# Optimization experiments

Measured on AMD Instinct MI355X. Metric: run time of the kernel, lower is better.

## Reference

```python
import math
import jax, jax.numpy as jnp
from jax import lax


D_MODEL = 2048
BATCH = 4
SEQ = 4096
DEPTH = 4

GRID_W = 64
CTX_LEN = 256
N_MIXERS = 3
N_RG_LAYERS = (DEPTH + N_MIXERS - 1) // N_MIXERS
N_RW_LAYERS = (DEPTH + N_MIXERS - 2) // N_MIXERS
N_RET_LAYERS = DEPTH // N_MIXERS
DEEPNORM_ALPHA = (2 * DEPTH) ** 0.25
DEEPNORM_BETA = (8 * DEPTH) ** -0.25
LN_EPS = 1e-5

D_RNN = D_MODEL
RG_BLOCKS = 8
RG_BLOCK = D_RNN // RG_BLOCKS
CONV_W = 4
RG_C = 8.0

RW_HEAD = 64
RW_HEADS = D_MODEL // RW_HEAD
RW_DECAY_LORA = 96
RW_ICL_LORA = 96
RW_GATE_LORA = 256
RW_DECAY_SCALE = math.exp(-0.5)
RW_GN_EPS = 64e-5

RET_HEADS = 8
RET_DK = D_MODEL // RET_HEADS
RET_DV = 2 * RET_DK
RET_CHUNK = 128
RET_QK = RET_HEADS * RET_DK
RET_V = RET_HEADS * RET_DV
RET_IN = 2 * RET_QK + 3 * RET_V

N_KEYS = 128
N_EXPERTS = N_KEYS * N_KEYS
PEER_HEADS = 8
PEER_DKEY = 256
PEER_DHALF = PEER_DKEY // 2
PEER_TOPK = 16
PEER_BLOCK = 128


def layer_norm(x, g, b):
    xf = x.astype(jnp.float32)
    mu = jnp.mean(xf, -1, keepdims=True)
    var = jnp.mean(jnp.square(xf - mu), -1, keepdims=True)
    return ((xf - mu) * lax.rsqrt(var + LN_EPS)).astype(x.dtype) * g + b


def head_norm(y, eps):
    yf = y.astype(jnp.float32)
    mu = jnp.mean(yf, -1, keepdims=True)
    var = jnp.mean(jnp.square(yf - mu), -1, keepdims=True)
    return ((yf - mu) * lax.rsqrt(var + eps)).astype(y.dtype)


def l2_normalize(t):
    tf = t.astype(jnp.float32)
    return (tf * lax.rsqrt(jnp.sum(tf * tf, -1, keepdims=True) + 1e-12)).astype(t.dtype)


def adaln_mod(cvec, w, b):
    return jnp.split(jax.nn.silu(cvec) @ w + b, 6, axis=-1)


def modulate(x, shift, scale):
    return x * (1.0 + scale) + shift


def q_shift(x):
    Bn, L, D = x.shape
    rows = L // GRID_W
    g = x.reshape(Bn, rows, GRID_W, D)
    q = D // 4
    left = jnp.pad(g[:, :, :-1, :q], ((0, 0), (0, 0), (1, 0), (0, 0)))
    right = jnp.pad(g[:, :, 1:, q:2 * q], ((0, 0), (0, 0), (0, 1), (0, 0)))
    up = jnp.pad(g[:, :-1, :, 2 * q:3 * q], ((0, 0), (1, 0), (0, 0), (0, 0)))
    down = jnp.pad(g[:, 1:, :, 3 * q:], ((0, 0), (0, 1), (0, 0), (0, 0)))
    return jnp.concatenate([left, right, up, down], -1).reshape(Bn, L, D)


def seq_shift(x):
    h = x.shape[-1] // 2
    prev = jnp.pad(x[:, :-1, :h], ((0, 0), (1, 0), (0, 0)))
    nxt = jnp.pad(x[:, 1:, h:], ((0, 0), (0, 1), (0, 0)))
    return jnp.concatenate([prev, nxt], -1)


def depthwise_conv_centred(x, w, b):
    L = x.shape[1]
    xp = jnp.pad(x, ((0, 0), (CONV_W // 2, CONV_W - 1 - CONV_W // 2), (0, 0)))
    return sum(xp[:, j:j + L] * w[j] for j in range(CONV_W)) + b


def linear_scan(a, b, h0, reverse):
    def op(l, r):
        return (l[0] * r[0], r[0] * l[1] + r[1])
    A, h = lax.associative_scan(op, (a, b), axis=1, reverse=reverse)
    return h if h0 is None else h + A * h0[:, None, :]


def rglru_coeffs(xc, gate_w, gate_b, lam):
    Bn, L, _ = xc.shape
    xb = xc.reshape(Bn, L, RG_BLOCKS, RG_BLOCK)
    pre = jnp.einsum('blnk,gnkj->gblnj', xb, gate_w).reshape(2, Bn, L, D_RNN) + gate_b[:, None, None, :]
    r_gate = jax.nn.sigmoid(pre[0])
    i_gate = jax.nn.sigmoid(pre[1])
    log_a = -RG_C * r_gate * jax.nn.softplus(-lam)
    a = jnp.exp(log_a)
    b = jnp.sqrt(-jnp.expm1(2.0 * log_a)) * (i_gate * xc)
    return a, b


def rglru_mixer(h_ctx, h_lat, w_in, conv_w, conv_b, gate_w, gate_b, lam, w_out, ctx_out):
    u_l = h_lat @ w_in
    xc_l = depthwise_conv_centred(u_l[..., D_RNN:], conv_w, conv_b)
    u_c = h_ctx @ (w_in if ctx_out else w_in[:, D_RNN:])
    xc_c = depthwise_conv_centred(u_c[..., -D_RNN:], conv_w, conv_b)
    rec_c, rec_l = [], []
    for d, rev in enumerate((False, True)):
        a_c, b_c = rglru_coeffs(xc_c, gate_w[d], gate_b[d], lam[d])
        h_c = linear_scan(a_c, b_c, None, rev)
        a_l, b_l = rglru_coeffs(xc_l, gate_w[d], gate_b[d], lam[d])
        rec_l.append(linear_scan(a_l, b_l, h_c[:, 0] if rev else h_c[:, -1], rev))
        rec_c.append(h_c)
    y_l = (jax.nn.gelu(u_l[..., :D_RNN]) * (rec_l[0] + rec_l[1])) @ w_out
    y_c = (jax.nn.gelu(u_c[..., :D_RNN]) * (rec_c[0] + rec_c[1])) @ w_out if ctx_out else None
    return y_c, y_l


def rw_heads(t):
    return t.reshape(t.shape[:-1] + (RW_HEADS, RW_HEAD))


def rwkv7_scan(r, v, kk, w, k, a, S0, reverse):
    def step(S, inp):
        r_t, v_t, kk_t, w_t, k_t, a_t = inp
        S = (S * w_t[:, :, None, :]
             - jnp.einsum('bhvk,bhk->bhv', S, kk_t)[..., None] * (kk_t * a_t)[:, :, None, :]
             + v_t[..., None] * k_t[:, :, None, :])
        return S, jnp.einsum('bhvk,bhk->bhv', S, r_t)
    xs = tuple(jnp.moveaxis(t, 1, 0) for t in (r, v, kk, w, k, a))
    S_end, y = lax.scan(step, S0, xs, reverse=reverse)
    return S_end, jnp.moveaxis(y, 0, 1)


def rwkv7_mixer(h_ctx, h_lat, mu, w_rkv, w_o, dec0, dec1, dec2, icl0, icl1, icl2,
                g1, g2, k_k, k_a, r_k, gn_g, gn_b, ctx_out):
    def project(h, shifted):
        xx = shifted - h
        mix = lambda m: h + xx * mu[m]
        r = mix(0) @ w_rkv[0]
        k = mix(1) @ w_rkv[1]
        v = mix(2) @ w_rkv[2]
        xw, xa = mix(3), mix(4)
        kk = l2_normalize(rw_heads(k * k_k))
        dirs = []
        for d in range(2):
            w = jnp.exp(-RW_DECAY_SCALE * jax.nn.sigmoid(dec0[d] + jnp.tanh(xw @ dec1[d]) @ dec2[d]))
            a = jax.nn.sigmoid(icl0[d] + (xa @ icl1[d]) @ icl2[d])
            kd = k * (1.0 + (a - 1.0) * k_a)
            dirs.append((rw_heads(w), rw_heads(kd), rw_heads(a)))
        return rw_heads(r), rw_heads(v), kk, dirs, h, xx

    def finish(p, ys):
        r, v, kk, dirs, h, xx = p
        Bn, L = r.shape[:2]
        y = head_norm(ys[0] + ys[1], RW_GN_EPS).reshape(Bn, L, D_MODEL) * gn_g + gn_b
        bonus = sum(jnp.sum(r * kd * r_k, -1, keepdims=True) * v for (_, kd, _) in dirs)
        g = jax.nn.sigmoid((h + xx * mu[5]) @ g1) @ g2
        return ((y + bonus.reshape(Bn, L, D_MODEL)) * g) @ w_o

    pc = project(h_ctx, seq_shift(h_ctx))
    pl = project(h_lat, q_shift(h_lat))
    S0 = jnp.zeros((h_lat.shape[0], RW_HEADS, RW_HEAD, RW_HEAD), h_lat.dtype)
    ys_c, ys_l = [], []
    for d, rev in enumerate((False, True)):
        S_ctx, yc = rwkv7_scan(pc[0], pc[1], pc[2], *pc[3][d], S0, rev)
        _, yl = rwkv7_scan(pl[0], pl[1], pl[2], *pl[3][d], S_ctx, rev)
        ys_c.append(yc)
        ys_l.append(yl)
    y_l = finish(pl, ys_l)
    y_c = finish(pc, ys_c) if ctx_out else None
    return y_c, y_l


def rotary(t, pos):
    half = t.shape[-1] // 2
    theta = 1.0 / (10000.0 ** jnp.linspace(0.0, 1.0, half, dtype=jnp.float32))
    ang = pos[:, None] * theta[None, :]
    cos = jnp.cos(ang)[None, :, None, :]
    sin = jnp.sin(ang)[None, :, None, :]
    t1 = t[..., :half].astype(jnp.float32)
    t2 = t[..., half:].astype(jnp.float32)
    return jnp.concatenate([t1 * cos - t2 * sin, t1 * sin + t2 * cos], -1).astype(t.dtype)


def retention_chunkwise(q, k, v, R0, log_gamma):
    Bn, H, L, _ = q.shape
    n_chunks = L // RET_CHUNK
    dt = q.dtype
    pos = jnp.arange(RET_CHUNK, dtype=jnp.float32)
    diff = pos[:, None] - pos[None, :]
    decay_mask = jnp.where(diff >= 0, jnp.exp(jnp.maximum(diff, 0.0) * log_gamma[:, None, None]), 0.0).astype(dt)
    xi = jnp.exp((pos + 1.0) * log_gamma[:, None]).astype(dt)[..., None]
    zeta = jnp.exp((RET_CHUNK - 1.0 - pos) * log_gamma[:, None]).astype(dt)[..., None]
    chunk_decay = jnp.exp(RET_CHUNK * log_gamma).astype(dt)[:, None, None]

    def chunks(t):
        return jnp.moveaxis(t.reshape(Bn, H, n_chunks, RET_CHUNK, t.shape[-1]), 2, 0)

    def step(R, qkv):
        qc, kc, vc = qkv
        scores = jnp.einsum('bhid,bhjd->bhij', qc, kc) * decay_mask
        o = jnp.einsum('bhij,bhje->bhie', scores, vc) + jnp.einsum('bhid,bhde->bhie', qc * xi, R)
        R = R * chunk_decay + jnp.einsum('bhjd,bhje->bhde', kc * zeta, vc)
        return R, o

    R, o = lax.scan(step, R0, (chunks(q), chunks(k), chunks(v)))
    return R, jnp.moveaxis(o, 0, 2).reshape(Bn, H, L, RET_DV)


def retention_mixer(h_ctx, h_lat, w_in, w_out, ctx_out):
    log_gamma = jnp.log1p(-jnp.exp2(-5.0 - jnp.arange(RET_HEADS, dtype=jnp.float32)))

    def split_heads(u, pos0):
        Bn, L, _ = u.shape
        pos = pos0 + jnp.arange(L, dtype=jnp.float32)
        q = rotary(u[..., :RET_QK].reshape(Bn, L, RET_HEADS, RET_DK), pos)
        k = rotary(u[..., RET_QK:2 * RET_QK].reshape(Bn, L, RET_HEADS, RET_DK), pos) * RET_DK ** -0.5
        v = u[..., 2 * RET_QK:2 * RET_QK + RET_V].reshape(Bn, L, RET_HEADS, RET_DV)
        return tuple(jnp.swapaxes(t, 1, 2) for t in (q, k, v))

    u_l = h_lat @ w_in
    u_c = h_ctx @ (w_in if ctx_out else w_in[:, :2 * RET_QK + RET_V])
    qc, kc, vc = split_heads(u_c, 0.0)
    ql, kl, vl = split_heads(u_l, float(CTX_LEN))
# ... rest of the reference not shown
```

## Files before the change

kernel.hip:

```cpp
#include <hip/hip_runtime.h>
#include <cstdio>
#include <cstring>

#define LAS __attribute__((address_space(3)))
typedef unsigned short bf16_t;
typedef short bf16x8 __attribute__((ext_vector_type(8)));
typedef float f32x4 __attribute__((ext_vector_type(4)));
typedef float f32x2 __attribute__((ext_vector_type(2)));
typedef unsigned u32x4 __attribute__((ext_vector_type(4)));
typedef unsigned u32x2 __attribute__((ext_vector_type(2)));
typedef __bf16 bf16v2 __attribute__((ext_vector_type(2)));

#ifndef DBG_ZERO
#define DBG_ZERO 0
#endif
#ifndef PROBE
#define PROBE 0
#endif
#define PROBE_REP(bit) for (int _rep = 0; _rep < (((PROBE) >> (bit)) & 1) + 1; ++_rep)
constexpr int D = 2048, NBATCH = 4, SEQ = 4096, CTX = 256;
constexpr int NCTX = NBATCH * CTX, NLAT = NBATCH * SEQ, T = NCTX + NLAT;
constexpr int SLEN = CTX + SEQ;
constexpr float ALPHA = 1.681792830507429f;
constexpr float LN_EPS = 1e-5f;
// ... 561 lines not shown
        int first = c.gw - (rot % c.ngw); if (first < 0) first += c.ngw;
        for (int it = first; it < items; it += c.ngw) {
            const int mat = it >> 5, sub = it & 31, kb = sub >> 3, nb32 = sub & 7;
            const int jl = mat >> 5, d = (mat >> 4) & 1, g = (mat >> 3) & 1, nblk = mat & 7;
            const int n0 = nb32 * 32, hf = n0 >> 7, pn = (d * 8 + nblk) * 2 + hf;
            transpose_item(P->in[I_RGGW] + (size_t)mat * 65536, 256, (bf16_t*)(ws + WS_RGGATE) + (size_t)jl * 8192 * 256, 256, kb * 64, n0, pn * 256 + g * 128 + (n0 & 127), scr, c.lane);
        }
        rot += items;
    }
    for (int m = 0; m < 3; ++m) tr_job(c, rot, P->in[I_RWRKV] + (size_t)m * D * D, D, D, D, (bf16_t*)(ws + WS_RW1), D, m * D);
    for (int d = 0; d < 2; ++d) {
        tr_job(c, rot, P->in[I_RWDEC1] + (size_t)d * D * 96, D, 96, 96, (bf16_t*)(ws + WS_RW1), D, 6144 + d * 96);
        tr_job(c, rot, P->in[I_RWICL1] + (size_t)d * D * 96, D, 96, 96, (bf16_t*)(ws + WS_RW1), D, 6400 + d * 96);
    }
    tr_job(c, rot, P->in[I_RWG1], D, 256, 256, (bf16_t*)(ws + WS_RW1), D, 6656);
    tr_job(c, rot, P->in[I_RWWO], D, D, D, (bf16_t*)(ws + WS_RWO), D, 0);
    tr_job(c, rot, P->in[I_RETWIN], D, 16384, 16384, (bf16_t*)(ws + WS_RETIN), D, 0);
    tr_job(c, rot, P->in[I_RETWOUT], 4096, D, D, (bf16_t*)(ws + WS_RETOUT), 4096, 0);
    }
    PROBE_REP(17) {
    for (size_t i0 = c.gtid; i0 < (size_t)4 * D * D / 8; i0 += 4 * (size_t)c.ngt) { f32x4 a[4], b[4];
#pragma unroll
        for (int u = 0; u < 4; ++u) { const size_t i = i0 + (size_t)u * c.ngt; if (i < (size_t)4 * D * D / 8) { a[u] = *(const f32x4*)(P->in[I_PWQ] + i * 8); b[u] = *(const f32x4*)(P->in[I_PWQ] + i * 8 + 4); } }
#pragma unroll
        for (int u = 0; u < 4; ++u) { const size_t i = i0 + (size_t)u * c.ngt; if (i < (size_t)4 * D * D / 8)
            *(u32x4*)((bf16_t*)(ws + WS_WQN) + i * 8) = (u32x4){cvt_pk_bf16(a[u][0], a[u][1]), cvt_pk_bf16(a[u][2], a[u][3]), cvt_pk_bf16(b[u][0], b[u][1]), cvt_pk_bf16(b[u][2], b[u][3])}; } }
    for (int i = c.gtid; i < 2 * 64 * (D / 8); i += c.ngt) { const int blk = i / (64 * (D / 8)), r = (i / (D / 8)) % 64, c8 = i % (D / 8);
        *(u32x4*)((bf16_t*)(ws + WS_RW1) + (size_t)(6144 + blk * 256 + 192 + r) * D + c8 * 8) = (u32x4){0u, 0u, 0u, 0u}; }
    for (int i = c.gtid; i < 4 * 2048 * 32; i += c.ngt) { const int c8 = i & 31, row = (i >> 5) & 2047, l = i >> 16; const int p = (row >> 7) & 1, col = c8 * 8;
        u32x4 o = (u32x4){0u, 0u, 0u, 0u};
        if ((col >> 7) == p) { const float* s = P->in[I_PKEYS] + ((size_t)l * 2048 + row) * 128 + (col & 127); const f32x4 a = *(const f32x4*)s, b = *(const f32x4*)(s + 4);
            o.x = cvt_pk_bf16(a[0], a[1]); o.y = cvt_pk_bf16(a[2], a[3]); o.z = cvt_pk_bf16(b[0], b[1]); o.w = cvt_pk_bf16(b[2], b[3]); }
        *(u32x4*)((bf16_t*)(ws + WS_KEYS) + ((size_t)l * 2048 + row) * 256 + col) = o; }
    for (int i = c.gtid; i < 10240 * 256; i += c.ngt) { const int kc = i & 255, r = i >> 8; float v = 0.f;
        if (r < 4096) { const int d = r >> 11, cc = r & 2047, k = kc - 96 * d; if (k >= 0 && k < 96) v = P->in[I_RWDEC2][((size_t)d * 96 + k) * D + cc]; }
        else if (r < 8192) { const int rr = r - 4096, d = rr >> 11, cc = rr & 2047, k = kc - 96 * d; if (k >= 0 && k < 96) v = P->in[I_RWICL2][((size_t)d * 96 + k) * D + cc]; }
        else v = P->in[I_RWG2][(size_t)kc * D + (r - 8192)];
        ((bf16_t*)(ws + WS_RW2))[i] = (bf16_t)(cvt_pk_bf16(v, 0.f) & 0xffffu); }
    }
    PROBE_REP(18)
    for (int i = c.gtid; i < 2 * 2 * D; i += c.ngt) ((float*)(ws + WS_SPT))[i] = -8.0f * log1pf(expf(-P->in[I_RGLAM][i]));
    PROBE_REP(18)
    for (int i = c.gtid; i < SLEN * 128; i += c.ngt) { const int pos = i >> 7, k = i & 127; const float theta = 1.0f / powf(10000.0f, (float)k / 127.0f); const float ang = (float)pos * theta;
        ((f32x2*)(ws + WS_CS))[i] = (f32x2){cosf(ang), sinf(ang)}; }
}
__device__ __forceinline__ void phase_modfin(KP P, const Ctx& c) {
    for (int i = c.gtid; i < 4 * 5 * 12288; i += c.ngt) { const int n = i % 12288, lv = i / 12288, l = lv / 5, v = lv % 5;
        float s = P->in[I_ADAB][l * 12288 + n];
        for (int kc = 0; kc < 8; ++kc) s += ((const float*)(P->ws + WS_MODP))[((size_t)(l * 8 + kc) * 5 + v) * 12288 + n];
        ((float*)(P->ws + WS_MOD))[i] = s; }
}
__device__ __forceinline__ void phase_xinit(KP P, const Ctx& c) {
    float* X = (float*)(P->ws + WS_X); bf16_t* A0 = (bf16_t*)(P->ws + WS_A0);
    for (size_t i0 = c.gtid; i0 < TD / 4; i0 += 4 * (size_t)c.ngt) {
        f32x4 x[4], sh[4], sc[4];
#pragma unroll
        for (int u = 0; u < 4; ++u) { const size_t i = i0 + (size_t)u * c.ngt; if (i < TD / 4) { const int row = (int)(i >> 9), c4 = (int)(i & 511) * 4;
            const float* src = row < NCTX ? P->in[I_CTX] + (size_t)row * D : P->in[I_X] + (size_t)(row - NCTX) * D; const int v = row_vec(row);
            x[u] = *(const f32x4*)(src + c4); sh[u] = *(const f32x4*)(modp(P, 0, v, 0) + c4); sc[u] = *(const f32x4*)(modp(P, 0, v, 1) + c4); } }
#pragma unroll
        for (int u = 0; u < 4; ++u) { const size_t i = i0 + (size_t)u * c.ngt; if (i < TD / 4) { const int row = (int)(i >> 9), c4 = (int)(i & 511) * 4;
            *(f32x4*)(X + (size_t)row * D + c4) = x[u];
            const f32x4 h = x[u] * (sc[u] + 1.0f) + sh[u];
            *(u32x2*)(A0 + (size_t)row * D + c4) = (u32x2){cvt_pk_bf16(h[0], h[1]), cvt_pk_bf16(h[2], h[3])}; } } }
}

__device__ __forceinline__ void phase_rg_conv(KP P, const Ctx& c, int jl) {
    const bf16_t* UR = (const bf16_t*)(P->ws + L_UR); bf16_t* XC = (bf16_t*)(P->ws + L_XC);
    const float* cw = P->in[I_RGCW] + (size_t)jl * 4 * D; const float* cb = P->in[I_RGCB] + (size_t)jl * D;
    const int c8 = (int)(c.gtid & 255) * 8;
    float w8[4][8], b8[8];
// ... 45 lines not shown
            for (int q = 0; q < 16; ++q) { const size_t o = ((size_t)bd * 64 + c0 + q) * D + ch; a[q] = CA[o]; hh[q] = CH[o]; }
#pragma unroll
            for (int q = 0; q < 16; ++q) { const size_t o = ((size_t)bd * 64 + c0 + q) * D + ch; CIN[o] = carry; carry = __expf(a[q]) * carry + hh[q]; } } }
}
template <int DIR> __device__ __forceinline__ void phase_rg_scan3(KP P, const Ctx& c) {
    const bf16_t* LA = (const bf16_t*)(P->ws + L_LA); const bf16_t* BB = (const bf16_t*)(P->ws + L_BB); const bf16_t* UG = (const bf16_t*)(P->ws + L_UG);
    const float* CIN = (const float*)(P->ws + WS_CIN); bf16_t* YIN = (bf16_t*)(P->ws + L_YIN); bf16_t* HF = (bf16_t*)(P->ws + L_XC);
    for (int u = c.gw; u < 2048; u += c.ngw) { const int b = u >> 9, ck = (u >> 3) & 63, ch = (u & 7) * 256 + c.lane * 4;
        const f32x4 h0 = *(const f32x4*)(CIN + ((size_t)(b * 2 + DIR) * 64 + ck) * D + ch); float h[4] = {h0[0], h0[1], h0[2], h0[3]};
        u32x2 nl[4], nb[4], nf[4], ng[4];
#define SC3_LOAD(s0_) do { _Pragma("unroll") for (int i_ = 0; i_ < 4; ++i_) { const int row_ = seq_row(b, DIR, ck * 68 + (s0_) + i_); const size_t o_ = ((size_t)row_ * 2 + DIR) * D + ch, q_ = (size_t)row_ * D + ch; \
            nl[i_] = *(const u32x2*)(LA + o_); nb[i_] = *(const u32x2*)(BB + o_); if (DIR == 1) { nf[i_] = *(const u32x2*)(HF + q_); ng[i_] = *(const u32x2*)(UG + q_); } } } while (0)
        SC3_LOAD(0);
#pragma unroll 1
        for (int s0 = 0; s0 < 68; s0 += 4) { u32x2 cl[4], cb[4], cf[4], cg[4];
#pragma unroll
            for (int i = 0; i < 4; ++i) { cl[i] = nl[i]; cb[i] = nb[i]; if (DIR == 1) { cf[i] = nf[i]; cg[i] = ng[i]; } }
            if (s0 + 4 < 68) SC3_LOAD(s0 + 4);
#pragma unroll
            for (int i = 0; i < 4; ++i) { const int row = seq_row(b, DIR, ck * 68 + s0 + i); const size_t q = (size_t)row * D + ch;
                const unsigned l0 = cl[i].x, l1 = cl[i].y, b0 = cb[i].x, b1 = cb[i].y;
                h[0] = __expf(bflo(l0)) * h[0] + bflo(b0); h[1] = __expf(bfhi(l0)) * h[1] + bfhi(b0); h[2] = __expf(bflo(l1)) * h[2] + bflo(b1); h[3] = __expf(bfhi(l1)) * h[3] + bfhi(b1);
                if (DIR == 0) { *(u32x2*)(HF + q) = (u32x2){cvt_pk_bf16(h[0], h[1]), cvt_pk_bf16(h[2], h[3])}; }
                else { const unsigned f0 = cf[i].x, f1 = cf[i].y, g0 = cg[i].x, g1 = cg[i].y;
                    *(u32x2*)(YIN + q) = (u32x2){cvt_pk_bf16(bflo(g0) * (bflo(f0) + h[0]), bfhi(g0) * (bfhi(f0) + h[1])), cvt_pk_bf16(bflo(g1) * (bflo(f1) + h[2]), bfhi(g1) * (bfhi(f1) + h[3]))}; } } }
#undef SC3_LOAD
    }
}

__device__ __forceinline__ void phase_ln_mid(KP P, const Ctx& c, int layer, int row_lo) {
    float* X = (float*)(P->ws + WS_X); bf16_t* H2 = (bf16_t*)(P->ws + WS_H2);
    const float* lg = P->in[I_LNG] + (size_t)(layer * 2 + 0) * D; const float* lb = P->in[I_LNB] + (size_t)(layer * 2 + 0) * D;
    f32x4 xn[8];
#define LN_ROW(i_) ((row_lo == 0 && (i_) < 2048) ? ((i_) ^ 1024) : (i_))
    { const int i0 = row_lo + c.gw; if (i0 < T) { const int r0 = LN_ROW(i0);
#pragma unroll
        for (int j = 0; j < 8; ++j) xn[j] = *(const f32x4*)(X + (size_t)r0 * D + c.lane * 4 + 256 * j); } }
    for (int ri = row_lo + c.gw; ri < T; ri += c.ngw) { const int row = LN_ROW(ri); float* xr = X + (size_t)row * D + c.lane * 4; const int v = row_vec(row);
        f32x4 x[8]; float s = 0.f;
#pragma unroll
        for (int j = 0; j < 8; ++j) x[j] = xn[j];
        if (ri + c.ngw < T) { const int rn = LN_ROW(ri + c.ngw);
#pragma unroll
            for (int j = 0; j < 8; ++j) xn[j] = *(const f32x4*)(X + (size_t)rn * D + c.lane * 4 + 256 * j); }
        if (row < NCTX) {
            const float* gp = modp(P, layer, v, 2) + c.lane * 4; const float* px = (const float*)(P->ws + WS_S) + (size_t)row * D + c.lane * 4; const int ns = layer == 2 ? 8 : 4;
#pragma unroll
            for (int j = 0; j < 8; ++j) { constexpr size_t PS = (size_t)NCTX * D;
                const f32x4 p0 = *(const f32x4*)(px + 256 * j), p1 = *(const f32x4*)(px + PS + 256 * j), p2 = *(const f32x4*)(px + 2 * PS + 256 * j), p3 = *(const f32x4*)(px + 3 * PS + 256 * j);
                f32x4 ps = (p0 + p1) + (p2 + p3);
                if (ns == 8) { const f32x4 p4 = *(const f32x4*)(px + 4 * PS + 256 * j), p5 = *(const f32x4*)(px + 5 * PS + 256 * j), p6 = *(const f32x4*)(px + 6 * PS + 256 * j), p7 = *(const f32x4*)(px + 7 * PS + 256 * j);
                    ps += (p4 + p5) + (p6 + p7); }
                x[j] = x[j] * ALPHA + *(const f32x4*)(gp + 256 * j) * ps;
                if (j & 1) asm volatile("" ::: "memory"); } }
#pragma unroll
        for (int j = 0; j < 8; ++j) s += (x[j][0] + x[j][1]) + (x[j][2] + x[j][3]);
        const float mean = wave_sum(s) * (1.0f / D); float q = 0.f;
#pragma unroll
        for (int j = 0; j < 8; ++j) { x[j] = x[j] - mean; q += (x[j][0] * x[j][0] + x[j][1] * x[j][1]) + (x[j][2] * x[j][2] + x[j][3] * x[j][3]); }
        const float rstd = rsqrtf(wave_sum(q) * (1.0f / D) + LN_EPS);
        const float* m3 = modp(P, layer, v, 3) + c.lane * 4; const float* m4 = modp(P, layer, v, 4) + c.lane * 4;
#pragma unroll
        for (int j = 0; j < 8; ++j) { const f32x4 g = *(const f32x4*)(lg + c.lane * 4 + 256 * j), bb = *(const f32x4*)(lb + c.lane * 4 + 256 * j);
            const f32x4 y = x[j] * rstd * g + bb; *(f32x4*)(xr + 256 * j) = y;
            const f32x4 h = y * (*(const f32x4*)(m4 + 256 * j) + 1.0f) + *(const f32x4*)(m3 + 256 * j);
            *(u32x2*)(H2 + (size_t)row * D + c.lane * 4 + 256 * j) = (u32x2){cvt_pk_bf16(h[0], h[1]), cvt_pk_bf16(h[2], h[3])}; } }
#undef LN_ROW
}

__device__ __forceinline__ float dot2bf(unsigned a, unsigned b, float s) { return __builtin_amdgcn_fdot2_f32_bf16(__builtin_bit_cast(bf16v2, a), __builtin_bit_cast(bf16v2, b), s, false); }
__device__ __forceinline__ float dot8(const u32x4 a, const u32x4 b, float s) {
    const unsigned a0 = a.x, a1 = a.y, a2 = a.z, a3 = a.w, b0 = b.x, b1 = b.y, b2 = b.z, b3 = b.w;
    s = dot2bf(a0, b0, s); s = dot2bf(a1, b1, s); s = dot2bf(a2, b2, s); s = dot2bf(a3, b3, s);
    return s;
}
template <int CTRL> __device__ __forceinline__ int dpp_movi(int x) { return __builtin_amdgcn_update_dpp(x, x, CTRL, 0xF, 0xF, false); }
__device__ __forceinline__ int row_max_i(int m) { m = max(m, dpp_movi<0xB1>(m)); m = max(m, dpp_movi<0x4E>(m)); m = max(m, dpp_movi<0x141>(m)); m = max(m, dpp_movi<0x140>(m)); return m; }
template <int PAT> __device__ __forceinline__ int swz(int v) { return __builtin_amdgcn_ds_swizzle(v, PAT); }
__device__ __forceinline__ int f2key(float f) { const int b = __float_as_int(f); return b ^ ((b >> 31) & 0x7fffffff); }
__device__ __forceinline__ float key2f(int k) { return __int_as_float(k ^ ((k >> 31) & 0x7fffffff)); }
__device__ __forceinline__ void row_max_i_pair(int& a, int& b) {
    asm volatile("s_nop 1\n\t"
        "v_max_i32_dpp %0, %0, %0 quad_perm:[1,0,3,2] row_mask:0xf bank_mask:0xf\n\tv_max_i32_dpp %1, %1, %1 quad_perm:[1,0,3,2] row_mask:0xf bank_mask:0xf\n\ts_nop 0\n\t"
        "v_max_i32_dpp %0, %0, %0 quad_perm:[2,3,0,1] row_mask:0xf bank_mask:0xf\n\tv_max_i32_dpp %1, %1, %1 quad_perm:[2,3,0,1] row_mask:0xf bank_mask:0xf\n\ts_nop 0\n\t"
        "v_max_i32_dpp %0, %0, %0 row_half_mirror row_mask:0xf bank_mask:0xf\n\tv_max_i32_dpp %1, %1, %1 row_half_mirror row_mask:0xf bank_mask:0xf\n\ts_nop 0\n\t"
        "v_max_i32_dpp %0, %0, %0 row_mirror row_mask:0xf bank_mask:0xf\n\tv_max_i32_dpp %1, %1, %1 row_mirror row_mask:0xf bank_mask:0xf"
        : "+v"(a), "+v"(b));
}
__device__ __forceinline__ void phase_peer_select(KP P, const Ctx& c, int row_lo) {
    const float* S = (const float*)(P->ws + WS_S); float* SW = (float*)(P->ws + WS_SELW);
    constexpr int KMIN = (int)0x80000000;
    const int nps = (2 * (T - row_lo) - c.gw + c.ngw - 1) / c.ngw;
    f32x4 sn[2][2];
#define SEL_LOAD(k) do { const int pid_ = 2 * row_lo + c.gw + (k) * c.ngw; const float* sp_ = S + (size_t)(pid_ >> 1) * D + (2 * (pid_ & 1)) * 512 + lane * 8; \
        sn[0][0] = *(const f32x4*)sp_; sn[0][1] = *(const f32x4*)(sp_ + 4); sn[1][0] = *(const f32x4*)(sp_ + 512); sn[1][1] = *(const f32x4*)(sp_ + 516); } while (0)
    { int lane = c.lane; asm volatile("" : "+v"(lane)); if (nps > 0) SEL_LOAD(0); }
    {
#pragma unroll 1
        for (int kk = 0; kk < nps; ++kk) {
            const int pid = 2 * row_lo + c.gw + kk * c.ngw, row = pid >> 1, pp = pid & 1;
// ... 162 lines not shown
                  const int pa = (int)__builtin_amdgcn_perm(g1, g0, 0x05010400u), pb = (int)__builtin_amdgcn_perm(g1, g0, 0x07030602u);
                  acc[4 * w + 0] = __builtin_amdgcn_fdot2_f32_bf16(__builtin_amdgcn_cvt_scalef32_pk_bf16_fp8(pa, 1.0f, false), cw, acc[4 * w + 0], false);
                  acc[4 * w + 1] = __builtin_amdgcn_fdot2_f32_bf16(__builtin_amdgcn_cvt_scalef32_pk_bf16_fp8(pa, 1.0f, true), cw, acc[4 * w + 1], false);
                  acc[4 * w + 2] = __builtin_amdgcn_fdot2_f32_bf16(__builtin_amdgcn_cvt_scalef32_pk_bf16_fp8(pb, 1.0f, false), cw, acc[4 * w + 2], false);
                  acc[4 * w + 3] = __builtin_amdgcn_fdot2_f32_bf16(__builtin_amdgcn_cvt_scalef32_pk_bf16_fp8(pb, 1.0f, true), cw, acc[4 * w + 3], false); } } }
        bf16_t* yp = Y + (size_t)t * D + db * 128 + seg * 16;
#pragma unroll
        for (int q = 0; q < 2; ++q) *(u32x4*)(yp + 8 * q) = (u32x4){cvt_pk_bf16(acc[8 * q], acc[8 * q + 1]), cvt_pk_bf16(acc[8 * q + 2], acc[8 * q + 3]), cvt_pk_bf16(acc[8 * q + 4], acc[8 * q + 5]), cvt_pk_bf16(acc[8 * q + 6], acc[8 * q + 7])};
    PEER_QUEUE_END
}
template <bool LAST>
__device__ __forceinline__ void phase_peer_final(KP P, const Ctx& c, int layer) {
    const bf16_t* Y = (const bf16_t*)(P->ws + P_Y); float* X = (float*)(P->ws + WS_X); bf16_t* A0 = (bf16_t*)(P->ws + WS_A0);
    const float* lg = P->in[I_LNG] + (size_t)(layer * 2 + 1) * D; const float* lb = P->in[I_LNB] + (size_t)(layer * 2 + 1) * D;
    const float ymul = ((DBG_ZERO >> (2 * layer + 1)) & 1) ? 0.f : 1.f;
    f32x4 xn[8]; u32x2 yn[8];
    { const int r0 = (LAST ? NCTX : 0) + c.gw; if (r0 < T) {
#pragma unroll
        for (int j = 0; j < 8; ++j) { xn[j] = *(const f32x4*)(X + (size_t)r0 * D + c.lane * 4 + 256 * j); yn[j] = *(const u32x2*)(Y + (size_t)r0 * D + c.lane * 4 + 256 * j); } } }
    for (int row = (LAST ? NCTX : 0) + c.gw; row < T; row += c.ngw) {
        int l4 = c.lane * 4; asm volatile("" : "+v"(l4));
        const int v = row_vec(row); const float* m5 = modp(P, layer, v, 5) + l4;
        f32x4 x[8]; float s = 0.f;
#pragma unroll
        for (int j = 0; j < 8; ++j) { const u32x2 yb = yn[j]; const f32x4 yv = (f32x4){bflo(yb.x), bfhi(yb.x), bflo(yb.y), bfhi(yb.y)};
            x[j] = xn[j] * ALPHA + *(const f32x4*)(m5 + 256 * j) * (yv * ymul); s += (x[j][0] + x[j][1]) + (x[j][2] + x[j][3]); }
        if (row + c.ngw < T) {
#pragma unroll
            for (int j = 0; j < 8; ++j) { xn[j] = *(const f32x4*)(X + (size_t)(row + c.ngw) * D + l4 + 256 * j); yn[j] = *(const u32x2*)(Y + (size_t)(row + c.ngw) * D + l4 + 256 * j); } }
        const float mean = wave_sum(s) * (1.0f / D); float q = 0.f;
#pragma unroll
        for (int j = 0; j < 8; ++j) { x[j] = x[j] - mean; q += (x[j][0] * x[j][0] + x[j][1] * x[j][1]) + (x[j][2] * x[j][2] + x[j][3] * x[j][3]); }
        const float rstd = rsqrtf(wave_sum(q) * (1.0f / D) + LN_EPS);
#pragma unroll
        for (int j = 0; j < 8; ++j) { const int o = l4 + 256 * j; const f32x4 y = x[j] * rstd * *(const f32x4*)(lg + o) + *(const f32x4*)(lb + o);
            if (LAST) { *(f32x4*)(P->out + (size_t)(row - NCTX) * D + o) = y; }
            else { *(f32x4*)(X + (size_t)row * D + o) = y;
                if (layer != 0) {
                const f32x4 hv = y * (*(const f32x4*)(modp(P, layer + 1, v, 1) + o) + 1.0f) + *(const f32x4*)(modp(P, layer + 1, v, 0) + o);
                *(u32x2*)(A0 + (size_t)row * D + o) = (u32x2){cvt_pk_bf16(hv[0], hv[1]), cvt_pk_bf16(hv[2], hv[3])}; } } }
    }
}

__device__ __forceinline__ void phase_rw_mix(KP P, const Ctx& c, int layer) {
    const float* X = (const float*)(P->ws + WS_X); bf16_t* AALL = (bf16_t*)(P->ws + L_AALL); const float* mu = P->in[I_RWMU];
    float mu8[6][8];
    { const int c8 = (int)(c.gtid & 255) * 8;
#pragma unroll
      for (int m = 0; m < 6; ++m) { const f32x4 a = *(const f32x4*)(mu + m * D + c8), b = *(const f32x4*)(mu + m * D + c8 + 4);
#pragma unroll
          for (int j = 0; j < 4; ++j) { mu8[m][j] = a[j]; mu8[m][4 + j] = b[j]; } } }
    for (size_t i = c.gtid; i < TD / 8; i += c.ngt) { const int row = (int)(i >> 8), c8 = (int)(i & 255) * 8; const int v = row_vec(row);
        int nb = -1;
        if (row < NCTX) { const int t = row & (CTX - 1); if (c8 < 1024) { if (t > 0) nb = row - 1; } else { if (t < CTX - 1) nb = row + 1; } }
        else { const int t = (row - NCTX) & (SEQ - 1), qd = c8 >> 9;
            if (qd == 0) { if ((t & 63) != 0) nb = row - 1; } else if (qd == 1) { if ((t & 63) != 63) nb = row + 1; }
            else if (qd == 2) { if (t >= 64) nb = row - 64; } else { if (t < SEQ - 64) nb = row + 64; } }
        const float* sh = modp(P, layer, v, 0) + c8; const float* sc = modp(P, layer, v, 1) + c8;
        float h[8], xx[8];
#pragma unroll
        for (int j = 0; j < 8; ++j) { h[j] = X[(size_t)row * D + c8 + j] * (1.0f + sc[j]) + sh[j]; }
#pragma unroll
        for (int j = 0; j < 8; ++j) { const float s = nb >= 0 ? X[(size_t)nb * D + c8 + j] * (1.0f + sc[j]) + sh[j] : 0.f; xx[j] = s - h[j]; }
#pragma unroll
        for (int m = 0; m < 6; ++m) { float o[8];
#pragma unroll
            for (int j = 0; j < 8; ++j) o[j] = h[j] + xx[j] * mu8[m][j];
            *(u32x4*)(AALL + (size_t)row * (6 * D) + m * D + c8) = (u32x4){cvt_pk_bf16(o[0], o[1]), cvt_pk_bf16(o[2], o[3]), cvt_pk_bf16(o[4], o[5]), cvt_pk_bf16(o[6], o[7])}; } }
}
__device__ __forceinline__ void phase_rw_scan(KP P, const Ctx& c) {
    const bf16_t* R = (const bf16_t*)(P->ws + L_RKV); const bf16_t* Kx = R + TD; const bf16_t* Vx = R + 2 * TD;
    const bf16_t* W = (const bf16_t*)(P->ws + L_W); const bf16_t* AD = (const bf16_t*)(P->ws + L_AD);
    LAS float* rL = (LAS float*)c.lds; LAS float* wL = rL + 4096; LAS float* kkL = rL + 8192; LAS float* bL = rL + 12288; LAS float* kdL = rL + 16384; LAS float* vL = rL + 20480; LAS float* yL = rL + 24576; LAS float* scL = rL + 28672;
// ... 220 lines not shown
    int t = threadIdx.x; asm volatile("" : "+v"(t));
    Ctx c; c.lds = lds; c.tid = t; c.lane = t & 63; c.wave = __builtin_amdgcn_readfirstlane(t >> 6);
    c.gw = blockIdx.x * 8 + c.wave; c.ngw = gridDim.x * 8; c.gtid = blockIdx.x * 512 + t; c.ngt = gridDim.x * 512; return c;
}
#define GRID_BAR() xcd_barrier(bar)
template <class Epi, class GT> __device__ __forceinline__ void run_gemm_m(LAS unsigned char* lds, const GT& g, int M, int N, const Epi& E) {
    pg8::StaticOrder S; S.init(M, N, (int)gridDim.x, (int)blockIdx.x); pg8::gemm_phase<Epi, GT>(lds, g, S, E);
}
template <class Epi, class GT> __device__ __forceinline__ void run_gemm(LAS unsigned char* lds, const GT& g, int N, const Epi& E, int pm0 = 0) {
    pg8::StaticOrder S; S.init(T, N, (int)gridDim.x, (int)blockIdx.x, pm0); pg8::gemm_phase<Epi, GT>(lds, g, S, E);
}
template <int LAYER, bool LAST> __device__ __forceinline__ void peer_phases(LAS unsigned char* lds, const XcdBarrier& bar) {
    phase_ln_mid(kp_fresh(), make_ctx(lds), LAYER, LAST ? NCTX : 0); GRID_BAR();
    PROBE_REP(2) { KP P = kp_fresh(); unsigned char* ws = P->ws; GPlain g{(const bf16_t*)(ws + WS_H2), (const bf16_t*)(ws + WS_WQ) + (size_t)LAYER * D * D, D, D, D}; EpiF32Plain E{(float*)(ws + WS_S), D}; run_gemm(lds, g, D, E, LAST ? 4 : 0);
        if (!LAST && _rep == 0) { constexpr int NR = 8 * 16384, SH = (NR + 2) / 3; const int lo = LAYER * SH, hi = (LAYER == 2) ? NR : (LAYER + 1) * SH;
            if ((int)gridDim.x == 256) { if ((int)blockIdx.x >= 32) peer_convert_rows(kp_fresh(), make_ctx(lds), lo, hi, (int)blockIdx.x - 32, 224); }
            else peer_convert_rows(kp_fresh(), make_ctx(lds), lo, hi, (int)blockIdx.x, (int)gridDim.x); }
        GRID_BAR(); }
    PROBE_REP(1) { phase_peer_select(kp_fresh(), make_ctx(lds), LAST ? NCTX : 0); GRID_BAR(); }
    PROBE_REP(0) { phase_peer_u(kp_fresh(), make_ctx(lds), LAYER, LAST ? NCTX : 0, _rep); GRID_BAR(); }
    phase_peer_c(kp_fresh(), make_ctx(lds), LAYER, LAST ? NCTX : 0); GRID_BAR();
    PROBE_REP(9) { phase_peer_v(kp_fresh(), make_ctx(lds), LAYER, LAST ? NCTX : 0, _rep); GRID_BAR(); }
    phase_peer_final<LAST>(kp_fresh(), make_ctx(lds), LAYER); GRID_BAR();
}
template <int LAYER, int JL> __device__ __forceinline__ void rg_phases(LAS unsigned char* lds, const XcdBarrier& bar) {
    PROBE_REP(6) { KP P = kp_fresh(); unsigned char* ws = P->ws; GPlain g{(const bf16_t*)(ws + WS_A0), (const bf16_t*)(ws + WS_RGIN) + (size_t)JL * 4096 * D, D, D, D}; EpiRgIn E{(bf16_t*)(ws + L_UG), (bf16_t*)(ws + L_UR)}; run_gemm(lds, g, 4096, E); GRID_BAR(); }
    PROBE_REP(7) { phase_rg_conv(kp_fresh(), make_ctx(lds), JL); GRID_BAR(); }
    { KP P = kp_fresh(); unsigned char* ws = P->ws; GGate g{(const bf16_t*)(ws + L_XC), (const bf16_t*)(ws + WS_RGGATE) + (size_t)JL * 8192 * 256, 256, D, 256};
      EpiRgGate E{(const bf16_t*)(ws + L_XC), (bf16_t*)(ws + L_LA), (bf16_t*)(ws + L_BB), P->in[I_RGGB] + (size_t)JL * 4 * D, (const float*)(ws + WS_SPT) + (size_t)JL * 2 * D}; PROBE_REP(11) { run_gemm(lds, g, 8192, E); GRID_BAR(); } }
    PROBE_REP(3) { phase_rg_scan1(kp_fresh(), make_ctx(lds)); GRID_BAR();
    phase_rg_scan2(kp_fresh(), make_ctx(lds)); GRID_BAR();
    phase_rg_scan3<0>(kp_fresh(), make_ctx(lds)); GRID_BAR();
    phase_rg_scan3<1>(kp_fresh(), make_ctx(lds)); GRID_BAR(); }
    { KP P = kp_fresh(); unsigned char* ws = P->ws; GPlain g{(const bf16_t*)(ws + L_YIN), (const bf16_t*)(ws + WS_RGOUT) + (size_t)JL * D * D, D, D, D}; EpiResid E{(float*)(ws + WS_X), modp(P, LAYER, 0, 2), ((DBG_ZERO >> (2 * LAYER)) & 1) ? 0.f : 1.f}; run_gemm(lds, g, D, E, 4);
      if (LAYER != 3) { GSplitK gs{(const bf16_t*)(ws + L_YIN), (const bf16_t*)(ws + WS_RGOUT) + (size_t)JL * D * D, 512, D, D}; EpiPartial Ep{(float*)(ws + WS_S)}; run_gemm_m(lds, gs, NCTX, 4 * D, Ep); } } GRID_BAR();
}
template <int LAYER> __device__ __forceinline__ void rw_phases(LAS unsigned char* lds, const XcdBarrier& bar) {
    PROBE_REP(7) { phase_rw_mix(kp_fresh(), make_ctx(lds), LAYER); GRID_BAR(); }
    PROBE_REP(6) { KP P = kp_fresh(); unsigned char* ws = P->ws; GRw1 g{(const bf16_t*)(ws + L_AALL), (const bf16_t*)(ws + WS_RW1), D, 6 * D, D}; EpiRw1 E{(bf16_t*)(ws + L_RKV), (bf16_t*)(ws + L_A2)}; run_gemm(lds, g, 6912, E); GRID_BAR(); }
    { KP P = kp_fresh(); unsigned char* ws = P->ws; GRw2 g{(const bf16_t*)(ws + L_A2), (const bf16_t*)(ws + WS_RW2), 256, 768, 256}; EpiRw2 E{(bf16_t*)(ws + L_W), (bf16_t*)(ws + L_AD), (bf16_t*)(ws + L_G), P->in[I_RWDEC0], P->in[I_RWICL0]}; PROBE_REP(12) { run_gemm(lds, g, 10240, E); GRID_BAR(); } }
    PROBE_REP(4) { phase_rw_scan(kp_fresh(), make_ctx(lds)); GRID_BAR(); }
    PROBE_REP(7) { phase_rw_finish(kp_fresh(), make_ctx(lds)); GRID_BAR(); }
    { KP P = kp_fresh(); unsigned char* ws = P->ws; GPlain g{(const bf16_t*)(ws + L_Z), (const bf16_t*)(ws + WS_RWO), D, D, D}; EpiResid E{(float*)(ws + WS_X), modp(P, LAYER, 0, 2), ((DBG_ZERO >> (2 * LAYER)) & 1) ? 0.f : 1.f}; run_gemm(lds, g, D, E, 4);
      GSplitK gs{(const bf16_t*)(ws + L_Z), (const bf16_t*)(ws + WS_RWO), 512, D, D}; EpiPartial Ep{(float*)(ws + WS_S)}; run_gemm_m(lds, gs, NCTX, 4 * D, Ep); } GRID_BAR();
}
template <int LAYER> __device__ __forceinline__ void ret_phases(LAS unsigned char* lds, const XcdBarrier& bar) {
    { KP P = kp_fresh(); unsigned char* ws = P->ws; GPlain g{(const bf16_t*)(ws + WS_A0), (const bf16_t*)(ws + WS_RETIN), D, D, D};
      EpiRetIn E{(bf16_t*)(ws + L_RQ), (bf16_t*)(ws + L_RK), (bf16_t*)(ws + L_RV), (bf16_t*)(ws + L_GF), (bf16_t*)(ws + L_GB), (const float*)(ws + WS_CS)}; PROBE_REP(10) { run_gemm(lds, g, 16384, E); GRID_BAR(); } }
    PROBE_REP(5) { phase_ret_scan(kp_fresh(), make_ctx(lds)); GRID_BAR(); }
    PROBE_REP(7) { phase_ret_merge(kp_fresh(), make_ctx(lds)); GRID_BAR(); }
    { KP P = kp_fresh(); unsigned char* ws = P->ws; GPlain g{(const bf16_t*)(ws + L_RZ), (const bf16_t*)(ws + WS_RETOUT), 4096, 4096, 4096}; EpiResid E{(float*)(ws + WS_X), modp(P, LAYER, 0, 2), ((DBG_ZERO >> (2 * LAYER)) & 1) ? 0.f : 1.f}; run_gemm(lds, g, D, E, 4);
      GSplitK gs{(const bf16_t*)(ws + L_RZ), (const bf16_t*)(ws + WS_RETOUT), 512, 4096, 4096}; EpiPartial Ep{(float*)(ws + WS_S)}; run_gemm_m(lds, gs, NCTX, 8 * D, Ep); } GRID_BAR();
}

__global__ void __launch_bounds__(512, 2) hybrid_fwd(Params Pkernarg) {
    extern __shared__ __attribute__((aligned(16))) unsigned char lds_raw[];
    LAS unsigned char* lds = (LAS unsigned char*)lds_raw;
    volatile LAS unsigned* MISC = (volatile LAS unsigned*)(lds + MISC_OFF);
    if (threadIdx.x < 64) MISC[threadIdx.x] = 0u;
    __syncthreads();
    XcdBarrier bar = xcd_barrier_post((unsigned*)(kp_fresh()->ws + WS_CTL) + 4096, MISC + 8);

    if ((PROBE >> 13) & 1) { for (int i = 0; i < 64; ++i) GRID_BAR(); }
    PROBE_REP(8) { phase_prologue(kp_fresh(), make_ctx(lds)); GRID_BAR(); }
    { KP P = kp_fresh(); unsigned char* ws = P->ws; GFold g{(const bf16_t*)(ws + WS_KEYS), (const bf16_t*)(ws + WS_WQN), 256, 256, D}; EpiBf16Plain E{(bf16_t*)(ws + WS_WQ), D}; run_gemm_m(lds, g, 4 * D, D, E); }
    phase_modfin(kp_fresh(), make_ctx(lds)); GRID_BAR();
    phase_xinit(kp_fresh(), make_ctx(lds)); GRID_BAR();
    rg_phases<0, 0>(lds, bar);  peer_phases<0, false>(lds, bar);
    rw_phases<1>(lds, bar);     peer_phases<1, false>(lds, bar);
    ret_phases<2>(lds, bar);    peer_phases<2, false>(lds, bar);
    rg_phases<3, 1>(lds, bar);  peer_phases<3, true>(lds, bar);
}

extern "C" void kernel_launch(void* const* d_in, const int* in_sizes, int n_in, void* d_out, int out_size, void* d_ws, size_t ws_size, hipStream_t stream) {
    static int grid = 0;
    if (!grid) {
        if (n_in != 37 || ws_size < WS_END) { fprintf(stderr, "kernel_launch: unexpected problem (n_in %d, ws %zu)\n", n_in, ws_size); grid = -1; return; }
        int dev = 0, cus = 0, per_cu = 0;
        if (hipGetDevice(&dev) != hipSuccess || hipDeviceGetAttribute(&cus, hipDeviceAttributeMultiprocessorCount, dev) != hipSuccess) { grid = -1; return; }
        if (hipFuncSetAttribute((const void*)hybrid_fwd, hipFuncAttributeMaxDynamicSharedMemorySize, LDS_BYTES) != hipSuccess) { fprintf(stderr, "kernel_launch: hipFuncSetAttribute failed\n"); grid = -1; return; }
        if (hipOccupancyMaxActiveBlocksPerMultiprocessor(&per_cu, (const void*)hybrid_fwd, 512, LDS_BYTES) != hipSuccess || per_cu < 1) { fprintf(stderr, "kernel_launch: occupancy query says %d\n", per_cu); grid = -1; return; }
        grid = cus;
    }
    if (grid <= 0) return;
    hipMemsetAsync((char*)d_ws + WS_CTL, 0, CTL_BYTES, stream);
// ... 6 lines not shown
```

Measured before the change: 10.89 ms.

## Write mixer output projection to scratch and fold residual into mid layer-norm

The mixer output GEMMs no longer apply the residual epilogue into X or run a separate split-K pass for context rows. They now write plain fp32 outputs for all rows to a scratch buffer. The mid layer-norm phase reads that buffer for every row and applies alpha*x + gate*y itself, with a prefetch of the next row, and the row-swizzle ordering is dropped. The final layer-norm and prologue loops also batch their parameter loads and unroll the strided conversion loop. This trades a read-modify-write of X and the context split-K partial sums for one extra fp32 write and read of the full activation.

After: 10.80 ms. Within noise of the previous version (-0.8%).

```diff
diff --git a/kernel.hip b/kernel.hip
--- a/kernel.hip
+++ b/kernel.hip
@@ -617,11 +617,16 @@
         if ((col >> 7) == p) { const float* s = P->in[I_PKEYS] + ((size_t)l * 2048 + row) * 128 + (col & 127); const f32x4 a = *(const f32x4*)s, b = *(const f32x4*)(s + 4);
             o.x = cvt_pk_bf16(a[0], a[1]); o.y = cvt_pk_bf16(a[2], a[3]); o.z = cvt_pk_bf16(b[0], b[1]); o.w = cvt_pk_bf16(b[2], b[3]); }
         *(u32x4*)((bf16_t*)(ws + WS_KEYS) + ((size_t)l * 2048 + row) * 256 + col) = o; }
-    for (int i = c.gtid; i < 10240 * 256; i += c.ngt) { const int kc = i & 255, r = i >> 8; float v = 0.f;
-        if (r < 4096) { const int d = r >> 11, cc = r & 2047, k = kc - 96 * d; if (k >= 0 && k < 96) v = P->in[I_RWDEC2][((size_t)d * 96 + k) * D + cc]; }
-        else if (r < 8192) { const int rr = r - 4096, d = rr >> 11, cc = rr & 2047, k = kc - 96 * d; if (k >= 0 && k < 96) v = P->in[I_RWICL2][((size_t)d * 96 + k) * D + cc]; }
-        else v = P->in[I_RWG2][(size_t)kc * D + (r - 8192)];
-        ((bf16_t*)(ws + WS_RW2))[i] = (bf16_t)(cvt_pk_bf16(v, 0.f) & 0xffffu); }
+    for (int i0 = c.gtid; i0 < 10240 * 256; i0 += 4 * c.ngt) { float v4[4];
+#pragma unroll
+        for (int u = 0; u < 4; ++u) { const int i = i0 + u * c.ngt; float v = 0.f;
+            if (i < 10240 * 256) { const int kc = i & 255, r = i >> 8;
+                if (r < 4096) { const int d = r >> 11, cc = r & 2047, k = kc - 96 * d; if (k >= 0 && k < 96) v = P->in[I_RWDEC2][((size_t)d * 96 + k) * D + cc]; }
+                else if (r < 8192) { const int rr = r - 4096, d = rr >> 11, cc = rr & 2047, k = kc - 96 * d; if (k >= 0 && k < 96) v = P->in[I_RWICL2][((size_t)d * 96 + k) * D + cc]; }
+                else v = P->in[I_RWG2][(size_t)kc * D + (r - 8192)]; }
+            v4[u] = v; }
+#pragma unroll
+        for (int u = 0; u < 4; ++u) { const int i = i0 + u * c.ngt; if (i < 10240 * 256) ((bf16_t*)(ws + WS_RW2))[i] = (bf16_t)(cvt_pk_bf16(v4[u], 0.f) & 0xffffu); } }
     }
     PROBE_REP(18)
     for (int i = c.gtid; i < 2 * 2 * D; i += c.ngt) ((float*)(ws + WS_SPT))[i] = -8.0f * log1pf(expf(-P->in[I_RGLAM][i]));
@@ -733,27 +738,19 @@
     float* X = (float*)(P->ws + WS_X); bf16_t* H2 = (bf16_t*)(P->ws + WS_H2);
     const float* lg = P->in[I_LNG] + (size_t)(layer * 2 + 0) * D; const float* lb = P->in[I_LNB] + (size_t)(layer * 2 + 0) * D;
     f32x4 xn[8];
-#define LN_ROW(i_) ((row_lo == 0 && (i_) < 2048) ? ((i_) ^ 1024) : (i_))
-    { const int i0 = row_lo + c.gw; if (i0 < T) { const int r0 = LN_ROW(i0);
-#pragma unroll
-        for (int j = 0; j < 8; ++j) xn[j] = *(const f32x4*)(X + (size_t)r0 * D + c.lane * 4 + 256 * j); } }
-    for (int ri = row_lo + c.gw; ri < T; ri += c.ngw) { const int row = LN_ROW(ri); float* xr = X + (size_t)row * D + c.lane * 4; const int v = row_vec(row);
+    const float* PB = (const float*)(P->ws + WS_S);
+    f32x4 pn[8];
+    { const int r0 = row_lo + c.gw; if (r0 < T) {
+#pragma unroll
+        for (int j = 0; j < 8; ++j) { xn[j] = *(const f32x4*)(X + (size_t)r0 * D + c.lane * 4 + 256 * j); pn[j] = *(const f32x4*)(PB + (size_t)r0 * D + c.lane * 4 + 256 * j); } } }
+    for (int row = row_lo + c.gw; row < T; row += c.ngw) { float* xr = X + (size_t)row * D + c.lane * 4; const int v = row_vec(row);
         f32x4 x[8]; float s = 0.f;
-#pragma unroll
-        for (int j = 0; j < 8; ++j) x[j] = xn[j];
-        if (ri + c.ngw < T) { const int rn = LN_ROW(ri + c.ngw);
-#pragma unroll
-            for (int j = 0; j < 8; ++j) xn[j] = *(const f32x4*)(X + (size_t)rn * D + c.lane * 4 + 256 * j); }
-        if (row < NCTX) {
-            const float* gp = modp(P, layer, v, 2) + c.lane * 4; const float* px = (const float*)(P->ws + WS_S) + (size_t)row * D + c.lane * 4; const int ns = layer == 2 ? 8 : 4;
-#pragma unroll
-            for (int j = 0; j < 8; ++j) { constexpr size_t PS = (size_t)NCTX * D;
-                const f32x4 p0 = *(const f32x4*)(px + 256 * j), p1 = *(const f32x4*)(px + PS + 256 * j), p2 = *(const f32x4*)(px + 2 * PS + 256 * j), p3 = *(const f32x4*)(px + 3 * PS + 256 * j);
-                f32x4 ps = (p0 + p1) + (p2 + p3);
-                if (ns == 8) { const f32x4 p4 = *(const f32x4*)(px + 4 * PS + 256 * j), p5 = *(const f32x4*)(px + 5 * PS + 256 * j), p6 = *(const f32x4*)(px + 6 * PS + 256 * j), p7 = *(const f32x4*)(px + 7 * PS + 256 * j);
-                    ps += (p4 + p5) + (p6 + p7); }
-                x[j] = x[j] * ALPHA + *(const f32x4*)(gp + 256 * j) * ps;
-                if (j & 1) asm volatile("" ::: "memory"); } }
+        { const float* gp = modp(P, layer, v, 2) + c.lane * 4;
+#pragma unroll
+          for (int j = 0; j < 8; ++j) x[j] = xn[j] * ALPHA + *(const f32x4*)(gp + 256 * j) * pn[j]; }
+        if (row + c.ngw < T) {
+#pragma unroll
+            for (int j = 0; j < 8; ++j) { xn[j] = *(const f32x4*)(X + (size_t)(row + c.ngw) * D + c.lane * 4 + 256 * j); pn[j] = *(const f32x4*)(PB + (size_t)(row + c.ngw) * D + c.lane * 4 + 256 * j); } }
 #pragma unroll
         for (int j = 0; j < 8; ++j) s += (x[j][0] + x[j][1]) + (x[j][2] + x[j][3]);
         const float mean = wave_sum(s) * (1.0f / D); float q = 0.f;
@@ -762,11 +759,15 @@
         const float rstd = rsqrtf(wave_sum(q) * (1.0f / D) + LN_EPS);
         const float* m3 = modp(P, layer, v, 3) + c.lane * 4; const float* m4 = modp(P, layer, v, 4) + c.lane * 4;
 #pragma unroll
-        for (int j = 0; j < 8; ++j) { const f32x4 g = *(const f32x4*)(lg + c.lane * 4 + 256 * j), bb = *(const f32x4*)(lb + c.lane * 4 + 256 * j);
-            const f32x4 y = x[j] * rstd * g + bb; *(f32x4*)(xr + 256 * j) = y;
-            const f32x4 h = y * (*(const f32x4*)(m4 + 256 * j) + 1.0f) + *(const f32x4*)(m3 + 256 * j);
-            *(u32x2*)(H2 + (size_t)row * D + c.lane * 4 + 256 * j) = (u32x2){cvt_pk_bf16(h[0], h[1]), cvt_pk_bf16(h[2], h[3])}; } }
-#undef LN_ROW
+        for (int jh = 0; jh < 2; ++jh) { f32x4 g4[4], b4[4], p4[4], q4[4];
+#pragma unroll
+            for (int jj = 0; jj < 4; ++jj) { const int j = 4 * jh + jj; g4[jj] = *(const f32x4*)(lg + c.lane * 4 + 256 * j); b4[jj] = *(const f32x4*)(lb + c.lane * 4 + 256 * j);
+                p4[jj] = *(const f32x4*)(m4 + 256 * j); q4[jj] = *(const f32x4*)(m3 + 256 * j); }
+#pragma unroll
+            for (int jj = 0; jj < 4; ++jj) { const int j = 4 * jh + jj;
+                const f32x4 y = x[j] * rstd * g4[jj] + b4[jj]; *(f32x4*)(xr + 256 * j) = y;
+                const f32x4 h = y * (p4[jj] + 1.0f) + q4[jj];
+                *(u32x2*)(H2 + (size_t)row * D + c.lane * 4 + 256 * j) = (u32x2){cvt_pk_bf16(h[0], h[1]), cvt_pk_bf16(h[2], h[3])}; } } }
 }
 
 __device__ __forceinline__ float dot2bf(unsigned a, unsigned b, float s) { return __builtin_amdgcn_fdot2_f32_bf16(__builtin_bit_cast(bf16v2, a), __builtin_bit_cast(bf16v2, b), s, false); }
@@ -995,13 +996,18 @@
 #pragma unroll
         for (int j = 0; j < 8; ++j) { x[j] = x[j] - mean; q += (x[j][0] * x[j][0] + x[j][1] * x[j][1]) + (x[j][2] * x[j][2] + x[j][3] * x[j][3]); }
         const float rstd = rsqrtf(wave_sum(q) * (1.0f / D) + LN_EPS);
-#pragma unroll
-        for (int j = 0; j < 8; ++j) { const int o = l4 + 256 * j; const f32x4 y = x[j] * rstd * *(const f32x4*)(lg + o) + *(const f32x4*)(lb + o);
-            if (LAST) { *(f32x4*)(P->out + (size_t)(row - NCTX) * D + o) = y; }
-            else { *(f32x4*)(X + (size_t)row * D + o) = y;
-                if (layer != 0) {
-                const f32x4 hv = y * (*(const f32x4*)(modp(P, layer + 1, v, 1) + o) + 1.0f) + *(const f32x4*)(modp(P, layer + 1, v, 0) + o);
-                *(u32x2*)(A0 + (size_t)row * D + o) = (u32x2){cvt_pk_bf16(hv[0], hv[1]), cvt_pk_bf16(hv[2], hv[3])}; } } }
+        const bool mk_a0 = !LAST && layer != 0;
+#pragma unroll
+        for (int jh = 0; jh < 2; ++jh) { f32x4 g4[4], b4[4], p4[4], q4[4];
+#pragma unroll
+            for (int jj = 0; jj < 4; ++jj) { const int o = l4 + 256 * (4 * jh + jj); g4[jj] = *(const f32x4*)(lg + o); b4[jj] = *(const f32x4*)(lb + o);
+                if (mk_a0) { p4[jj] = *(const f32x4*)(modp(P, layer + 1, v, 1) + o); q4[jj] = *(const f32x4*)(modp(P, layer + 1, v, 0) + o); } }
+#pragma unroll
+            for (int jj = 0; jj < 4; ++jj) { const int j = 4 * jh + jj, o = l4 + 256 * j; const f32x4 y = x[j] * rstd * g4[jj] + b4[jj];
+                if (LAST) { *(f32x4*)(P->out + (size_t)(row - NCTX) * D + o) = y; }
+                else { *(f32x4*)(X + (size_t)row * D + o) = y;
+                    if (mk_a0) { const f32x4 hv = y * (p4[jj] + 1.0f) + q4[jj];
+                        *(u32x2*)(A0 + (size_t)row * D + o) = (u32x2){cvt_pk_bf16(hv[0], hv[1]), cvt_pk_bf16(hv[2], hv[3])}; } } } }
     }
 }
 
@@ -1288,8 +1294,7 @@
     phase_rg_scan2(kp_fresh(), make_ctx(lds)); GRID_BAR();
     phase_rg_scan3<0>(kp_fresh(), make_ctx(lds)); GRID_BAR();
     phase_rg_scan3<1>(kp_fresh(), make_ctx(lds)); GRID_BAR(); }
-    { KP P = kp_fresh(); unsigned char* ws = P->ws; GPlain g{(const bf16_t*)(ws + L_YIN), (const bf16_t*)(ws + WS_RGOUT) + (size_t)JL * D * D, D, D, D}; EpiResid E{(float*)(ws + WS_X), modp(P, LAYER, 0, 2), ((DBG_ZERO >> (2 * LAYER)) & 1) ? 0.f : 1.f}; run_gemm(lds, g, D, E, 4);
-      if (LAYER != 3) { GSplitK gs{(const bf16_t*)(ws + L_YIN), (const bf16_t*)(ws + WS_RGOUT) + (size_t)JL * D * D, 512, D, D}; EpiPartial Ep{(float*)(ws + WS_S)}; run_gemm_m(lds, gs, NCTX, 4 * D, Ep); } } GRID_BAR();
+    { KP P = kp_fresh(); unsigned char* ws = P->ws; GPlain g{(const bf16_t*)(ws + L_YIN), (const bf16_t*)(ws + WS_RGOUT) + (size_t)JL * D * D, D, D, D}; EpiF32Plain E{(float*)(ws + WS_S), D}; run_gemm(lds, g, D, E, LAYER == 3 ? 4 : 0); } GRID_BAR();
 }
 template <int LAYER> __device__ __forceinline__ void rw_phases(LAS unsigned char* lds, const XcdBarrier& bar) {
     PROBE_REP(7) { phase_rw_mix(kp_fresh(), make_ctx(lds), LAYER); GRID_BAR(); }
@@ -1297,16 +1302,14 @@
     { KP P = kp_fresh(); unsigned char* ws = P->ws; GRw2 g{(const bf16_t*)(ws + L_A2), (const bf16_t*)(ws + WS_RW2), 256, 768, 256}; EpiRw2 E{(bf16_t*)(ws + L_W), (bf16_t*)(ws + L_AD), (bf16_t*)(ws + L_G), P->in[I_RWDEC0], P->in[I_RWICL0]}; PROBE_REP(12) { run_gemm(lds, g, 10240, E); GRID_BAR(); } }
     PROBE_REP(4) { phase_rw_scan(kp_fresh(), make_ctx(lds)); GRID_BAR(); }
     PROBE_REP(7) { phase_rw_finish(kp_fresh(), make_ctx(lds)); GRID_BAR(); }
-    { KP P = kp_fresh(); unsigned char* ws = P->ws; GPlain g{(const bf16_t*)(ws + L_Z), (const bf16_t*)(ws + WS_RWO), D, D, D}; EpiResid E{(float*)(ws + WS_X), modp(P, LAYER, 0, 2), ((DBG_ZERO >> (2 * LAYER)) & 1) ? 0.f : 1.f}; run_gemm(lds, g, D, E, 4);
-      GSplitK gs{(const bf16_t*)(ws + L_Z), (const bf16_t*)(ws + WS_RWO), 512, D, D}; EpiPartial Ep{(float*)(ws + WS_S)}; run_gemm_m(lds, gs, NCTX, 4 * D, Ep); } GRID_BAR();
+    { KP P = kp_fresh(); unsigned char* ws = P->ws; GPlain g{(const bf16_t*)(ws + L_Z), (const bf16_t*)(ws + WS_RWO), D, D, D}; EpiF32Plain E{(float*)(ws + WS_S), D}; run_gemm(lds, g, D, E); } GRID_BAR();
 }
 template <int LAYER> __device__ __forceinline__ void ret_phases(LAS unsigned char* lds, const XcdBarrier& bar) {
     { KP P = kp_fresh(); unsigned char* ws = P->ws; GPlain g{(const bf16_t*)(ws + WS_A0), (const bf16_t*)(ws + WS_RETIN), D, D, D};
       EpiRetIn E{(bf16_t*)(ws + L_RQ), (bf16_t*)(ws + L_RK), (bf16_t*)(ws + L_RV), (bf16_t*)(ws + L_GF), (bf16_t*)(ws + L_GB), (const float*)(ws + WS_CS)}; PROBE_REP(10) { run_gemm(lds, g, 16384, E); GRID_BAR(); } }
     PROBE_REP(5) { phase_ret_scan(kp_fresh(), make_ctx(lds)); GRID_BAR(); }
     PROBE_REP(7) { phase_ret_merge(kp_fresh(), make_ctx(lds)); GRID_BAR(); }
-    { KP P = kp_fresh(); unsigned char* ws = P->ws; GPlain g{(const bf16_t*)(ws + L_RZ), (const bf16_t*)(ws + WS_RETOUT), 4096, 4096, 4096}; EpiResid E{(float*)(ws + WS_X), modp(P, LAYER, 0, 2), ((DBG_ZERO >> (2 * LAYER)) & 1) ? 0.f : 1.f}; run_gemm(lds, g, D, E, 4);
-      GSplitK gs{(const bf16_t*)(ws + L_RZ), (const bf16_t*)(ws + WS_RETOUT), 512, 4096, 4096}; EpiPartial Ep{(float*)(ws + WS_S)}; run_gemm_m(lds, gs, NCTX, 8 * D, Ep); } GRID_BAR();
+    { KP P = kp_fresh(); unsigned char* ws = P->ws; GPlain g{(const bf16_t*)(ws + L_RZ), (const bf16_t*)(ws + WS_RETOUT), 4096, 4096, 4096}; EpiF32Plain E{(float*)(ws + WS_S), D}; run_gemm(lds, g, D, E); } GRID_BAR();
 }
 
 __global__ void __launch_bounds__(512, 2) hybrid_fwd(Params Pkernarg) {
```
